# Performance work log

Hardware: AMD Instinct MI355X
Metric: run time of the kernel (lower is better)

Reference implementation:

```python
"""One layer of a bidirectional hybrid encoder trunk with parallel head groups.

Inputs:
  x : (BATCH, SEQ, D_MODEL) float32 residual stream
  p : (DEPTH, BATCH, SEQ, PLE_DIM) float32 per-layer input embeddings
  plus per-layer parameters stacked on a leading DEPTH axis.
Output: (BATCH, SEQ, D_MODEL).

Per layer: h_n = RMSNorm(h); one combined input projection of h_n is split into
  [attention q | k | v | attention gate | SSM input u | SSM gate].
  Group A: 8-head / 2-kv-head grouped-query attention, per-head RMS-normalised
    q and k, 2-D axial rotary positions (row = t // GRID_W, col = t % GRID_W),
    bidirectional, evaluated in 128-query blocks; output * silu(gate_A).
  Group B: bidirectional S5-style complex-diagonal SSM, 64 channel groups of 16
    channels, each group driving a 64-dim complex state (MIMO), ZOH discretised,
    forward + backward associative scans summed, y = Re(C x) + D u, then
    GELU + GLU; output * silu(gate_B).
  Concatenate both groups -> single output projection -> residual add.
  Per-layer embedding: h += sigmoid(RMSNorm(h) W_g) * (p[i] W_p).
Final RMSNorm.
"""
import jax, jax.numpy as jnp
from jax import lax
import numpy as np

D_MODEL = 2048
BATCH = 2
SEQ = 4096
DEPTH = 1

GRID_W = 64
PLE_DIM = 256
D_ATTN = 1024
N_HEADS = 8
N_KV_HEADS = 2
HEAD_DIM = D_ATTN // N_HEADS
ROPE_THETA = 10000.0
Q_BLOCK = 128
D_SSM = 1024
SSM_GROUP = 16
N_SSM_GROUPS = D_SSM // SSM_GROUP
SSM_STATE = 64
DT_MIN = 0.001
DT_MAX = 0.1
D_MIX = D_ATTN + D_SSM
D_KV = N_KV_HEADS * HEAD_DIM
IN_SPLITS = (D_ATTN, D_KV, D_KV, D_ATTN, D_SSM, D_SSM)
D_IN = sum(IN_SPLITS)
EPS = 1e-6


def rms_norm(x, g):
    xf = x.astype(jnp.float32)
    y = xf * lax.rsqrt(jnp.mean(xf * xf, axis=-1, keepdims=True) + EPS)
    return (y * g.astype(jnp.float32)).astype(x.dtype)


def _rotate(x, ang):
    x1, x2 = jnp.split(x, 2, axis=-1)
    c = jnp.cos(ang)[None, :, None, :]
    s = jnp.sin(ang)[None, :, None, :]
    return jnp.concatenate([x1 * c - x2 * s, x2 * c + x1 * s], axis=-1)


def axial_rope(x, ang_row, ang_col):
    xf = x.astype(jnp.float32)
    half = x.shape[-1] // 2
    out = jnp.concatenate([_rotate(xf[..., :half], ang_row),
                           _rotate(xf[..., half:], ang_col)], axis=-1)
    return out.astype(x.dtype)


def grid_angles(L):
    rows_n = L // GRID_W
    rows = jnp.repeat(jnp.arange(rows_n), GRID_W).astype(jnp.float32)
    cols = jnp.tile(jnp.arange(GRID_W), rows_n).astype(jnp.float32)
    n_freq = HEAD_DIM // 4
    inv_freq = ROPE_THETA ** (-jnp.arange(n_freq, dtype=jnp.float32) / n_freq)
    return rows[:, None] * inv_freq[None, :], cols[:, None] * inv_freq[None, :]


def block_attention(q, k, v):
    bsz, L, H, Dh = q.shape
    kv = k.shape[2]
    rep = H // kv
    nb = L // Q_BLOCK
    scale = Dh ** -0.5
    qb = q.reshape(bsz, nb, Q_BLOCK, kv, rep, Dh).transpose(1, 0, 2, 3, 4, 5)

    def one_block(qblk):
        s = jnp.einsum('bqkrd,bskd->bkrqs', qblk, k).astype(jnp.float32) * scale
        pr = jax.nn.softmax(s, axis=-1).astype(v.dtype)
        return jnp.einsum('bkrqs,bskd->bqkrd', pr, v)

    o = lax.map(one_block, qb)
    return o.transpose(1, 0, 2, 3, 4, 5).reshape(bsz, L, H * Dh)


def _lin_combine(e1, e2):
    a1, b1 = e1
    a2, b2 = e2
    return a1 * a2, a2 * b1 + b2


def s5_bidirectional(u, a_re, a_im, log_dt, b_re, b_im, c_re, c_im, d):
    bsz, L, _ = u.shape
    ug = u.astype(jnp.float32).reshape(bsz, L, N_SSM_GROUPS, SSM_GROUP)
    uc = ug.astype(jnp.complex64)
    y = d.astype(jnp.float32).reshape(N_SSM_GROUPS, SSM_GROUP) * ug
    for direction in range(2):
        lam = lax.complex(jnp.minimum(a_re[direction].astype(jnp.float32), -1e-4),
                          a_im[direction].astype(jnp.float32))
        dt = jnp.exp(log_dt[direction].astype(jnp.float32))[:, None]
        lam_bar = jnp.exp(lam * dt)
        bmat = lax.complex(b_re[direction].astype(jnp.float32),
                           b_im[direction].astype(jnp.float32))
        b_bar = ((lam_bar - 1.0) / lam)[..., None] * bmat
        bu = jnp.einsum('blgh,gph->blgp', uc, b_bar)
        a = jnp.broadcast_to(lam_bar, bu.shape)
        _, xs = lax.associative_scan(_lin_combine, (a, bu), axis=1,
                                     reverse=(direction == 1))
        cmat = lax.complex(c_re[direction].astype(jnp.float32),
                           c_im[direction].astype(jnp.float32))
        y = y + jnp.real(jnp.einsum('blgp,ghp->blgh', xs, cmat))
    return y.reshape(bsz, L, D_SSM)


def setup_inputs(seed: int = 0) -> dict:
    key = jax.random.key(seed)
    ks = jax.random.split(key, 24)
    f32 = jnp.float32
    G, P, H = N_SSM_GROUPS, SSM_STATE, SSM_GROUP
    nrm = lambda k, shape, s: jax.random.normal(k, shape, f32) * s
    x = jax.random.normal(ks[0], (BATCH, SEQ, D_MODEL), f32)
    p = jax.random.normal(ks[1], (DEPTH, BATCH, SEQ, PLE_DIM), f32)
    norm_mix = 1.0 + nrm(ks[2], (DEPTH, D_MODEL), 0.02)
    w_in = nrm(ks[3], (DEPTH, D_MODEL, D_IN), D_MODEL ** -0.5)
    q_norm = 1.0 + nrm(ks[4], (DEPTH, HEAD_DIM), 0.02)
    k_norm = 1.0 + nrm(ks[5], (DEPTH, HEAD_DIM), 0.02)
    ssm_a_re = -0.5 + nrm(ks[6], (DEPTH, 2, G, P), 0.01)
    ssm_a_im = (np.pi * jnp.arange(P, dtype=f32))[None, None, None, :] + nrm(ks[7], (DEPTH, 2, G, P), 0.01)
    ssm_log_dt = jax.random.uniform(ks[8], (DEPTH, 2, G), f32,
                                    minval=float(np.log(DT_MIN)), maxval=float(np.log(DT_MAX)))
    ssm_b_re = nrm(ks[9], (DEPTH, 2, G, P, H), (0.5 / H) ** 0.5)
    ssm_b_im = nrm(ks[10], (DEPTH, 2, G, P, H), (0.5 / H) ** 0.5)
    ssm_c_re = nrm(ks[11], (DEPTH, 2, G, H, P), (0.5 / P) ** 0.5)
    ssm_c_im = nrm(ks[12], (DEPTH, 2, G, H, P), (0.5 / P) ** 0.5)
    ssm_d = nrm(ks[13], (DEPTH, D_SSM), 1.0)
    w_glu = nrm(ks[14], (DEPTH, D_SSM, 2 * D_SSM), D_SSM ** -0.5)
    b_glu = nrm(ks[15], (DEPTH, 2 * D_SSM), 0.01)
    w_out = nrm(ks[16], (DEPTH, D_MIX, D_MODEL), D_MIX ** -0.5)
    norm_ple = 1.0 + nrm(ks[17], (DEPTH, D_MODEL), 0.02)
    w_ple_gate = nrm(ks[18], (DEPTH, D_MODEL, D_MODEL), D_MODEL ** -0.5)
    w_ple_proj = nrm(ks[19], (DEPTH, PLE_DIM, D_MODEL), PLE_DIM ** -0.5)
    norm_final = 1.0 + nrm(ks[20], (D_MODEL,), 0.02)
    return {"x": x, "p": p, "norm_mix": norm_mix, "w_in": w_in,
            "q_norm": q_norm, "k_norm": k_norm,
            "ssm_a_re": ssm_a_re, "ssm_a_im": ssm_a_im, "ssm_log_dt": ssm_log_dt,
            "ssm_b_re": ssm_b_re, "ssm_b_im": ssm_b_im,
            "ssm_c_re": ssm_c_re, "ssm_c_im": ssm_c_im, "ssm_d": ssm_d,
            "w_glu": w_glu, "b_glu": b_glu, "w_out": w_out,
            "norm_ple": norm_ple, "w_ple_gate": w_ple_gate, "w_ple_proj": w_ple_proj,
            "norm_final": norm_final}


def reference(x, p, norm_mix, w_in, q_norm, k_norm, ssm_a_re, ssm_a_im, ssm_log_dt,
              ssm_b_re, ssm_b_im, ssm_c_re, ssm_c_im, ssm_d, w_glu, b_glu, w_out,
              norm_ple, w_ple_gate, w_ple_proj, norm_final):
    bsz, L, _ = x.shape
    ang_row, ang_col = grid_angles(L)
    split_idx = list(np.cumsum(IN_SPLITS)[:-1])
    h = x
    for i in range(DEPTH):
        hn = rms_norm(h, norm_mix[i])
        z = hn @ w_in[i]
        q, k, v, gate_a, u, gate_s = jnp.split(z, split_idx, axis=-1)

        q = q.reshape(bsz, L, N_HEADS, HEAD_DIM)
        k = k.reshape(bsz, L, N_KV_HEADS, HEAD_DIM)
        v = v.reshape(bsz, L, N_KV_HEADS, HEAD_DIM)
        q = axial_rope(rms_norm(q, q_norm[i]), ang_row, ang_col)
        k = axial_rope(rms_norm(k, k_norm[i]), ang_row, ang_col)
        y_attn = block_attention(q, k, v) * jax.nn.silu(gate_a)

        y_ssm = s5_bidirectional(u, ssm_a_re[i], ssm_a_im[i], ssm_log_dt[i],
                                 ssm_b_re[i], ssm_b_im[i], ssm_c_re[i], ssm_c_im[i],
                                 ssm_d[i])
        y_ssm = jax.nn.gelu(y_ssm).astype(x.dtype)
        glu = y_ssm @ w_glu[i] + b_glu[i]
        y_ssm = glu[..., :D_SSM] * jax.nn.sigmoid(glu[..., D_SSM:])
        y_ssm = y_ssm * jax.nn.silu(gate_s)

        h = h + jnp.concatenate([y_attn, y_ssm], axis=-1) @ w_out[i]

        gate = jax.nn.sigmoid(rms_norm(h, norm_ple[i]) @ w_ple_gate[i])
        h = h + gate * (p[i] @ w_ple_proj[i])
    return rms_norm(h, norm_final)
```

## Files before the change

### kernel.hip

```cpp
#include <hip/hip_runtime.h>
#include <hip/hip_cooperative_groups.h>
#include <cstdio>
#include <cstdint>
namespace cg = cooperative_groups;

#define LAS __attribute__((address_space(3)))
typedef unsigned short bf16_t;
typedef short bf16x8 __attribute__((ext_vector_type(8)));
typedef short s16x4 __attribute__((ext_vector_type(4)));
typedef float f32x4 __attribute__((ext_vector_type(4)));
typedef float f32x16 __attribute__((ext_vector_type(16)));
typedef unsigned u32x4 __attribute__((ext_vector_type(4)));
typedef unsigned u32x2 __attribute__((ext_vector_type(2)));

constexpr int T = 8192, SEQ = 4096, DM = 2048, DIN = 4608, DATT = 1024, DKV = 256, DSSM = 1024, PLE = 256;
constexpr int NG = 64, NCH = T / 16;
constexpr float EPS = 1e-6f;
#ifndef PH_MASK
#define PH_MASK 0xff
#endif
#ifndef GLDS_AUX
#define GLDS_AUX 0
#endif
#ifndef REP_MASK
#define REP_MASK 0
#endif

constexpr size_t MiB = 1u << 20;
constexpr size_t WS_W1T = 1 * MiB, WS_WGLUT = 19 * MiB, WS_WOT = 23 * MiB, WS_WGT = 31 * MiB, WS_WPT = 39 * MiB;
constexpr size_t WS_ROPE = 40 * MiB, WS_RINV = 40 * MiB + 65536, WS_LB16 = 40 * MiB + 131072, WS_SSQ1 = 41 * MiB, WS_SSQ2 = 42 * MiB;
constexpr size_t WS_PB = 43 * MiB, WS_WIN = 47 * MiB, WS_WBIG = 55 * MiB;
constexpr size_t WS_XB = 71 * MiB;
constexpr size_t WS_Q = 103 * MiB, WS_K = 119 * MiB, WS_V = 123 * MiB, WS_GA = 127 * MiB, WS_GS = 143 * MiB;
constexpr size_t WS_UCAT = 159 * MiB;
constexpr size_t WS_YMIX = 191 * MiB, WS_YS = 223 * MiB, WS_END = 239 * MiB;

constexpr int RING_BYTES = 131072, XCH_OFF = RING_BYTES, R2_OFF = RING_BYTES + 4096, XBST_OFF = RING_BYTES + 8192, LDS_BYTES = 147456;
constexpr size_t WS_BAR = 65536, WS_CTL_BYTES = 131072;

struct Args {
    const float *x, *p, *norm_mix, *w_in, *q_norm, *k_norm, *a_re, *a_im, *log_dt, *b_re, *b_im, *c_re, *c_im, *ssm_d, *w_glu, *b_glu, *w_out, *norm_ple, *w_ple_gate, *w_ple_proj, *norm_final;
    float* out; unsigned char* ws;
};

typedef __bf16 bf16s_;
__device__ __forceinline__ unsigned f2bf(float f) { return (unsigned)__builtin_bit_cast(unsigned short, (bf16s_)f); }
typedef float f32x2_ __attribute__((ext_vector_type(2)));
typedef __bf16 bf16x2_ __attribute__((ext_vector_type(2)));
__device__ __forceinline__ unsigned pk2(float lo, float hi) { const f32x2_ v = {lo, hi}; return __builtin_bit_cast(unsigned, __builtin_convertvector(v, bf16x2_)); }
__device__ __forceinline__ float bf2f(unsigned short b) { return __builtin_bit_cast(float, (unsigned)b << 16); }
__device__ __forceinline__ float bflo(unsigned w) { return __builtin_bit_cast(float, w << 16); }
__device__ __forceinline__ float bfhi(unsigned w) { return __builtin_bit_cast(float, w & 0xffff0000u); }
__device__ __forceinline__ unsigned cvt_pk_bf16(float lo, float hi) { unsigned r; asm volatile("v_cvt_pk_bf16_f32 %0, %1, %2" : "=v"(r) : "v"(lo), "v"(hi)); return r; }
__device__ __forceinline__ float sigmoidf_(float v) { return __builtin_amdgcn_rcpf(1.f + __builtin_amdgcn_exp2f(-1.4426950408889634f * v)); }
__device__ __forceinline__ float siluf_(float v) { return v * __builtin_amdgcn_rcpf(1.f + __builtin_amdgcn_exp2f(-1.4426950408889634f * v)); }
__device__ __forceinline__ float gelu_tanh(float v) { const float t = (-1.5957691216057308f * 1.4426950408889634f) * (v + 0.044715f * v * v * v); return v * __builtin_amdgcn_rcpf(1.f + __builtin_amdgcn_exp2f(t)); }
template <int K> __device__ __forceinline__ float swz_xor(float v) { return __int_as_float(__builtin_amdgcn_ds_swizzle(__float_as_int(v), (K << 10) | 0x1f)); }
__device__ __forceinline__ float sum_xor32(float v) { auto rr = __builtin_amdgcn_permlane32_swap(__float_as_uint(v), __float_as_uint(v), false, false); return __uint_as_float(rr[0]) + __uint_as_float(rr[1]); }
__device__ __forceinline__ float wave_sum(float v) { v += swz_xor<1>(v); v += swz_xor<2>(v); v += swz_xor<4>(v); v += swz_xor<8>(v); v += swz_xor<16>(v); return sum_xor32(v); }
#define LDS_WAIT() asm volatile("s_waitcnt lgkmcnt(0)" ::: "memory")
__device__ __forceinline__ int lane_id_opaque() { int l = __builtin_amdgcn_mbcnt_hi(~0u, __builtin_amdgcn_mbcnt_lo(~0u, 0u)); asm volatile("" : "+v"(l)); return l; }

namespace pg8 {
constexpr int BM = 256, BK = 64, HALF = 128, HTB = HALF * BK * 2, NXCD = 8, WGM = 8;
__host__ __device__ __forceinline__ int lds_byte(int r, int c) { const int st = (r >> 4) * 2 + (c >> 5), rr = r & 15, cc = c & 31, ob = rr * 64 + cc * 2; return st * 1024 + (ob ^ (((ob >> 9) & 1) << 5)); }
__host__ __device__ __forceinline__ void stage_rc(int b, int& R, int& C) { const int st = b / 1024, sb = b % 1024, swz = sb ^ (((sb >> 9) & 1) << 5); R = (st >> 1) * 16 + swz / 64; C = (st & 1) * 32 + (swz % 64) / 2; }
__host__ __device__ __forceinline__ int perm32(int rho) { const int n = rho >> 4, i = rho & 15; return 8 * (i >> 2) + 4 * n + (i & 3); }

struct Unit { int pm, pn, z; };
struct Gemm { const bf16_t* A; const bf16_t* Bt; int K, lda, ldb; size_t zA, zB; };

struct StaticOrder {
    int nM, nN, nwg, G, c;
    __device__ void init(int M, int N, int G_, int c_) { nM = M / BM; nN = N / BM; nwg = nM * nN; G = G_; c = c_; }
    __device__ bool next(int i, Unit& u) const {
        const long L = (long)i * G + c; if (L >= nwg) return false;
        int wgid = (int)L; { const int q = nwg / NXCD, r = nwg % NXCD, xcd = wgid % NXCD, off = wgid / NXCD; wgid = (xcd < r ? xcd * (q + 1) : r * (q + 1) + (xcd - r) * q) + off; }
        const int nig = WGM * nN, gid = wgid / nig, fm = gid * WGM, gsz = (nM - fm) < WGM ? (nM - fm) : WGM;
        u.pm = fm + ((wgid % nig) % gsz); u.pn = (wgid % nig) / gsz; u.z = 0; return true;
    }
};
struct BatchOrder {
    int n, G, c;
    __device__ bool next(int i, Unit& u) const { const int L = i * G + c; if (L >= n) return false; u.z = L >> 1; u.pm = L & 1; u.pn = 0; return true; }
};

struct ListOrder {
    int L0, n, stride;
    __device__ bool next(int i, Unit& u) const { const int L = L0 + i * stride; if (L < 0 || L >= n) return false;
        const int x = L & 7, j = L >> 3; u.pm = 4 * x + (j >> 2); u.pn = j & 3; u.z = 0; return true; }
};
template <class Epi, class Sched, bool ALIGN_EPI>
__device__ __forceinline__ void gemm_phase(LAS unsigned char* lds, const Gemm g, const Sched& S, const Epi& E, const int wid) {
    const int lane = lane_id_opaque(), tid = wid * 64 + lane, wr = wid >> 2, wc = wid & 3, fr = lane & 15, fq = lane >> 4;
    const int K = g.K, nt = K / BK;
    unsigned voffA[2], voffB[2];
#pragma unroll
    for (int i = 0; i < 2; ++i) { int R, C; stage_rc(tid * 16 + i * 8192, R, C); const int Rb = (R & ~31) + perm32(R & 31);
        voffA[i] = (unsigned)(R * g.lda + C) * 2u; voffB[i] = (unsigned)(Rb * g.ldb + C) * 2u; }
    const size_t kstep = (size_t)(BK * 2);
    const size_t hstepA = (size_t)HALF * g.lda * 2, hstepB = (size_t)HALF * g.ldb * 2;
    const size_t tstepA = 2 * hstepA, tstepB = 2 * hstepB;
    const unsigned ldsw = (unsigned)wid * 1024u;
    const int aoff = lds_byte(wr * 64 + fr, fq * 8), boff = lds_byte(wc * 32 + fr, fq * 8);
#define PG8_SA(b, h) (((b) * 2 + (h)) * HTB)
#define PG8_SB(b, h) ((4 + (b) * 2 + (h)) * HTB)
#define PG8_STAGE(bufoff, gbase, voff) do { _Pragma("unroll") for (int _i = 0; _i < 2; ++_i) \
        __builtin_amdgcn_global_load_lds((const unsigned*)((const char*)(gbase) + (voff)[_i]), (LAS unsigned*)(lds + (bufoff) + ldsw + _i * 8192), 16, 0, GLDS_AUX); } while (0)
#define PG8_LDA(dst, b, h) do { _Pragma("unroll") for (int m = 0; m < 4; ++m) _Pragma("unroll") for (int k = 0; k < 2; ++k) dst[m][k] = *(const LAS bf16x8*)(lds + PG8_SA(b, h) + aoff + m * 2048 + k * 1024); } while (0)
#define PG8_LDB(dst, b, h) do { _Pragma("unroll") for (int n = 0; n < 2; ++n) _Pragma("unroll") for (int k = 0; k < 2; ++k) dst[n][k] = *(const LAS bf16x8*)(lds + PG8_SB(b, h) + boff + n * 2048 + k * 1024); } while (0)
#define PG8_MMA(ai, bj, At, Bt) do { __builtin_amdgcn_s_setprio(1); _Pragma("unroll") for (int m = 0; m < 4; ++m) _Pragma("unroll") for (int n = 0; n < 2; ++n) _Pragma("unroll") for (int k = 0; k < 2; ++k) \
        acc[ai][bj][m][n] = __builtin_amdgcn_mfma_f32_16x16x32_bf16(Bt[n][k], At[m][k], acc[ai][bj][m][n], 0, 0, 0); __builtin_amdgcn_s_setprio(0); } while (0)
#define PG8_WAIT_V(n) asm volatile("s_waitcnt vmcnt(" #n ")" ::: "memory")
#define PG8_WAIT_L(n) asm volatile("s_waitcnt lgkmcnt(" #n ")" ::: "memory")
#define PG8_BAR __builtin_amdgcn_s_barrier()
#define PG8_SCHED __builtin_amdgcn_sched_barrier(0)
    Unit cur, nxt; int ui = 0;
    if (!S.next(0, cur)) return;
    f32x4 acc[2][2][4][2];
#pragma unroll
    for (int a = 0; a < 2; ++a)
#pragma unroll
        for (int b = 0; b < 2; ++b)
#pragma unroll
            for (int m = 0; m < 4; ++m)
#pragma unroll
                for (int n = 0; n < 2; ++n) acc[a][b][m][n] = (f32x4){0.f, 0.f, 0.f, 0.f};
    bf16x8 At[4][2], B0[2][2], B1[2][2];
    const char* cA = (const char*)g.A + (size_t)cur.z * g.zA + (size_t)cur.pm * tstepA; const char* cB = (const char*)g.Bt + (size_t)cur.z * g.zB + (size_t)cur.pn * tstepB;
    PG8_STAGE(PG8_SB(0, 0), cB, voffB); PG8_STAGE(PG8_SB(0, 1), cB + hstepB, voffB); PG8_STAGE(PG8_SA(0, 0), cA, voffA); PG8_STAGE(PG8_SA(0, 1), cA + hstepA, voffA);
    if (wr == 1) PG8_BAR;
    PG8_WAIT_V(2); PG8_BAR;
    PG8_STAGE(PG8_SB(1, 0), cB + kstep, voffB); PG8_STAGE(PG8_SA(1, 0), cA + kstep, voffA); PG8_STAGE(PG8_SB(1, 1), cB + hstepB + kstep, voffB);
    PG8_WAIT_V(6); PG8_BAR;
    for (;;) {
        const bool has_next = S.next(ui + 1, nxt);
        const char* nA = has_next ? (const char*)g.A + (size_t)nxt.z * g.zA + (size_t)nxt.pm * tstepA : cA;
        const char* nB = has_next ? (const char*)g.Bt + (size_t)nxt.z * g.zB + (size_t)nxt.pn * tstepB : cB;
        for (int t = 0; t < nt; t += 2) {
            const bool last = (t == nt - 2);
            const char* a1 = cA + (size_t)(t + 1) * kstep;
            const char* a2 = last ? nA : cA + (size_t)(t + 2) * kstep; const char* b2 = last ? nB : cB + (size_t)(t + 2) * kstep;
            const char* a3 = a2 + kstep; const char* b3 = b2 + kstep;
            PG8_LDB(B0, 0, 0); PG8_LDB(B1, 0, 1); PG8_SCHED; PG8_LDA(At, 0, 0); PG8_STAGE(PG8_SA(1, 1), a1 + hstepA, voffA);
            PG8_WAIT_V(8); PG8_WAIT_L(0); PG8_BAR; PG8_MMA(0, 0, At, B0); PG8_MMA(0, 1, At, B1); PG8_BAR; PG8_SCHED;
            PG8_LDA(At, 0, 1); PG8_STAGE(PG8_SB(0, 0), b2, voffB); PG8_STAGE(PG8_SB(0, 1), b2 + hstepB, voffB); PG8_STAGE(PG8_SA(0, 0), a2, voffA);
            PG8_WAIT_V(8); PG8_WAIT_L(0); PG8_BAR; PG8_MMA(1, 0, At, B0); PG8_MMA(1, 1, At, B1); PG8_BAR; PG8_SCHED;
            PG8_LDB(B0, 1, 0); PG8_LDB(B1, 1, 1); PG8_SCHED; PG8_LDA(At, 1, 0); PG8_STAGE(PG8_SA(0, 1), a2 + hstepA, voffA);
            PG8_WAIT_V(8); PG8_WAIT_L(0); PG8_BAR; PG8_MMA(0, 0, At, B0); PG8_MMA(0, 1, At, B1); PG8_BAR; PG8_SCHED;
            PG8_LDA(At, 1, 1); PG8_STAGE(PG8_SB(1, 0), b3, voffB); PG8_STAGE(PG8_SB(1, 1), b3 + hstepB, voffB); PG8_STAGE(PG8_SA(1, 0), a3, voffA);
            PG8_WAIT_V(8); PG8_WAIT_L(0); PG8_BAR; PG8_MMA(1, 0, At, B0); PG8_MMA(1, 1, At, B1); PG8_BAR; PG8_SCHED;
        }
        if constexpr (ALIGN_EPI) { if (wr == 0) PG8_BAR; }
        if constexpr (!Epi::AFTER_DRAIN) E(acc, cur, wr, wc, fr, fq);
        if (!has_next) break;
#pragma unroll
        for (int a = 0; a < 2; ++a)
#pragma unroll
            for (int b = 0; b < 2; ++b)
#pragma unroll
                for (int m = 0; m < 4; ++m)
#pragma unroll
                    for (int n = 0; n < 2; ++n) acc[a][b][m][n] = (f32x4){0.f, 0.f, 0.f, 0.f};
        cur = nxt; cA = nA; cB = nB; ++ui;
        if constexpr (ALIGN_EPI) { if (wr == 1) PG8_BAR; }
    }
    PG8_WAIT_V(0);
    if constexpr (!ALIGN_EPI) { if (wr == 0) PG8_BAR; }
    PG8_BAR;
    if constexpr (Epi::AFTER_DRAIN) E.fused(acc, cur, wr, wc, lds, wid);
#undef PG8_SA
#undef PG8_SB
#undef PG8_STAGE
#undef PG8_LDA
#undef PG8_LDB
#undef PG8_MMA
#undef PG8_WAIT_V
#undef PG8_WAIT_L
#undef PG8_BAR
#undef PG8_SCHED
}

#define EPI_FOR_ROWS _Pragma("unroll") for (int ai = 0; ai < 2; ++ai) _Pragma("unroll") for (int m = 0; m < 4; ++m)
#define EPI_ROWDEF const int rit = ai * HALF + wr * 64 + m * 16 + fr; const int row = u.pm * BM + rit; (void)rit; (void)row;

struct Epi1 {
    static constexpr bool AFTER_DRAIN = false;
    const float* rinv; const float* qnw; const float* knw; const float2* rope;
    bf16_t *Q, *Kb, *Vb, *GA, *GS, *UCAT; LAS float* xch; int pn0;
    __device__ __forceinline__ void operator()(const f32x4 (&acc)[2][2][4][2], const Unit& u, int wr, int wc, int, int) const {
        const int l_ = lane_id_opaque(), fr = l_ & 15, fq = l_ >> 4;
        const int pn = u.pn + pn0;
        if (pn <= 4) {
            float ss[2][4], rv[2][4];
            EPI_FOR_ROWS { EPI_ROWDEF const float r = rinv[row]; rv[ai][m] = r; float s = 0.f;
#pragma unroll
                for (int bj = 0; bj < 2; ++bj)
#pragma unroll
                    for (int n = 0; n < 2; ++n) { const f32x4 v = acc[ai][bj][m][n] * r; s += (v[0] * v[0] + v[1] * v[1]) + (v[2] * v[2] + v[3] * v[3]); }
                s += swz_xor<16>(s); s = sum_xor32(s); ss[ai][m] = s;
                if (fq == 0) xch[wc * 256 + rit] = s; }
            LDS_WAIT(); __builtin_amdgcn_s_barrier(); asm volatile("" ::: "memory");
            const int half = wc & 1, hd = wc >> 1;
            const float* nw = (pn < 4 ? qnw : knw) + 64 * half + 8 * fq;
            float w1[8], w2[8];
#pragma unroll
            for (int i = 0; i < 8; ++i) { w1[i] = nw[i]; w2[i] = nw[32 + i]; }
            EPI_FOR_ROWS { EPI_ROWDEF const float tot = ss[ai][m] + xch[(wc ^ 1) * 256 + rit];
                const float sc = rv[ai][m] * rsqrtf(tot * (1.f / 128.f) + EPS);
                const int t = row & (SEQ - 1); const int pos = half ? (t & 63) : (t >> 6);
                const float2* rp = rope + pos * 32 + 8 * fq;
                float o1[8], o2[8];
#pragma unroll
                for (int n = 0; n < 2; ++n)
#pragma unroll
                    for (int e = 0; e < 4; ++e) { const int i = 4 * n + e; const float2 cs = rp[i];
                        const float x1 = acc[ai][0][m][n][e] * sc * w1[i], x2 = acc[ai][1][m][n][e] * sc * w2[i];
                        o1[i] = x1 * cs.x - x2 * cs.y; o2[i] = x2 * cs.x + x1 * cs.y; }
                bf16_t* dst = (pn < 4) ? Q + (size_t)row * DATT + (2 * pn + hd) * 128 + 64 * half + 8 * fq : Kb + (size_t)row * DKV + hd * 128 + 64 * half + 8 * fq;
                u32x4 a; a.x = pk2(o1[0], o1[1]); a.y = pk2(o1[2], o1[3]); a.z = pk2(o1[4], o1[5]); a.w = pk2(o1[6], o1[7]);
                u32x4 b; b.x = pk2(o2[0], o2[1]); b.y = pk2(o2[2], o2[3]); b.z = pk2(o2[4], o2[5]); b.w = pk2(o2[6], o2[7]);
                *(u32x4*)dst = a; *(u32x4*)(dst + 32) = b; }
        } else {
            const int lg0 = 4 * (wc >> 1) + 2 * (wc & 1);
            EPI_FOR_ROWS { EPI_ROWDEF const float r = rinv[row];
#pragma unroll
                for (int bj = 0; bj < 2; ++bj) { const int L = 256 * pn + 32 * (lg0 + bj) + 8 * fq;
                    f32x4 v0 = acc[ai][bj][m][0] * r, v1 = acc[ai][bj][m][1] * r; bf16_t* dst;
                    if (pn == 5) dst = Vb + (size_t)row * DKV + (L - 1280);
                    else if (pn < 10) dst = GA + (size_t)row * DATT + (L - 1536);
                    else if (pn < 14) { const int Lu = L - 2560; dst = UCAT + ((size_t)(Lu >> 4) * NCH + (row >> 4)) * 512 + (row & 15) * 16 + (Lu & 15); }
                    else dst = GS + (size_t)row * DSSM + (L - 3584);
                    if ((pn >= 6 && pn < 10) || pn >= 14) {
#pragma unroll
                        for (int e = 0; e < 4; ++e) { v0[e] = siluf_(v0[e]); v1[e] = siluf_(v1[e]); } }
                    u32x4 w; w.x = pk2(v0[0], v0[1]); w.y = pk2(v0[2], v0[3]); w.z = pk2(v1[0], v1[1]); w.w = pk2(v1[2], v1[3]);
                    *(u32x4*)dst = w; } }
        }
    }
};
struct EpiS1 {
    static constexpr bool AFTER_DRAIN = true;
    const float* lb16; bf16_t* UCAT;
    __device__ __forceinline__ void operator()(const f32x4 (&)[2][2][4][2], const Unit&, int, int, int, int) const {}
    __device__ __forceinline__ void fused(const f32x4 (&acc)[2][2][4][2], const Unit& u, int wr, int wc, LAS unsigned char* lds, int wid) const {
        const int l_ = lane_id_opaque(), fr = l_ & 15, fq = l_ >> 4;
        LAS float* Tl = (LAS float*)lds;
#pragma unroll
        for (int d = 0; d < 2; ++d) {
            EPI_FOR_ROWS { const int rit = ai * HALF + wr * 64 + m * 16 + fr; LAS float* rp = Tl + rit * 128 + wc * 32 + 8 * fq;
                *(LAS f32x4*)rp = acc[ai][d][m][0]; *(LAS f32x4*)(rp + 4) = acc[ai][d][m][1]; }
            LDS_WAIT(); __builtin_amdgcn_s_barrier(); asm volatile("" ::: "memory");
            {
                const int p = l_; const float lr = lb16[((u.z * 2 + d) * 64 + p) * 2], li = lb16[((u.z * 2 + d) * 64 + p) * 2 + 1];
                LAS float* SEG = (LAS float*)(lds + XCH_OFF);
                float xr = 0.f, xi = 0.f;
#pragma unroll 8
                for (int i = 0; i < 32; ++i) { const int cc = wid * 32 + i, c = d ? 255 - cc : cc;
                    const float sr = Tl[c * 128 + p], si = Tl[c * 128 + 64 + p];
                    Tl[c * 128 + p] = xr; Tl[c * 128 + 64 + p] = xi;
                    const float nr = lr * xr - li * xi + sr; xi = lr * xi + li * xr + si; xr = nr; }
                SEG[(wid * 64 + p) * 2] = xr; SEG[(wid * 64 + p) * 2 + 1] = xi;
                LDS_WAIT(); __builtin_amdgcn_s_barrier(); asm volatile("" ::: "memory");
                float l32r = lr, l32i = li;
#pragma unroll
                for (int q = 0; q < 5; ++q) { const float t = l32r * l32r - l32i * l32i; l32i = 2.f * l32r * l32i; l32r = t; }
                float er = 0.f, ei = 0.f;
                for (int j = 0; j < wid; ++j) { const float tr = SEG[(j * 64 + p) * 2], ti = SEG[(j * 64 + p) * 2 + 1];
                    const float nr = l32r * er - l32i * ei + tr; ei = l32r * ei + l32i * er + ti; er = nr; }
#pragma unroll 8
                for (int i = 0; i < 32; ++i) { const int cc = wid * 32 + i, c = d ? 255 - cc : cc;
                    const float tr = Tl[c * 128 + p] + er, ti = Tl[c * 128 + 64 + p] + ei;
                    Tl[c * 128 + p] = __uint_as_float(pk2(tr, ti));
                    const float nr = lr * er - li * ei; ei = lr * ei + li * er; er = nr; }
            }
            LDS_WAIT(); __builtin_amdgcn_s_barrier(); asm volatile("" ::: "memory");
            {   bf16_t* ub = UCAT + ((size_t)u.z * NCH + u.pm * 256) * 512 + 256 + d * 128;
#pragma unroll
                for (int i = 0; i < 8; ++i) { const int q = wid * 64 + l_ + 512 * i, r = q >> 4, c8 = (q & 15) * 8;
                    *(u32x4*)(ub + (size_t)r * 512 + c8) = *(const LAS u32x4*)((LAS bf16_t*)(Tl + r * 128) + c8); } }
            LDS_WAIT(); __builtin_amdgcn_s_barrier(); asm volatile("" ::: "memory");
        }
    }
};
struct EpiS2 {
    static constexpr bool AFTER_DRAIN = false;
    bf16_t* YS;
    __device__ __forceinline__ void operator()(const f32x4 (&acc)[2][2][4][2], const Unit& u, int wr, int wc, int, int) const {
        const int l_ = lane_id_opaque(), fr = l_ & 15, fq = l_ >> 4;
        EPI_FOR_ROWS { EPI_ROWDEF
#pragma unroll
            for (int bj = 0; bj < 2; ++bj) { const int c = bj * HALF + wc * 32 + 8 * fq; const int j = c >> 4, h0 = c & 15;
                const f32x4 v0 = acc[ai][bj][m][0], v1 = acc[ai][bj][m][1];
                u32x4 w; w.x = pk2(gelu_tanh(v0[0]), gelu_tanh(v0[1])); w.y = pk2(gelu_tanh(v0[2]), gelu_tanh(v0[3])); w.z = pk2(gelu_tanh(v1[0]), gelu_tanh(v1[1])); w.w = pk2(gelu_tanh(v1[2]), gelu_tanh(v1[3]));
                *(u32x4*)(YS + ((size_t)row * 16 + j) * DSSM + u.z * 16 + h0) = w; } }
    }
};
struct EpiGlu {
    static constexpr bool AFTER_DRAIN = false;
    const float* bglu; const bf16_t* GS; bf16_t* YMIX;
    __device__ __forceinline__ void operator()(const f32x4 (&acc)[2][2][4][2], const Unit& u, int wr, int wc, int, int) const {
        const int l_ = lane_id_opaque(), fr = l_ & 15, fq = l_ >> 4;
        const int a0 = 128 * u.pn + 32 * wc + 8 * fq;
        float bv[8], bg[8];
#pragma unroll
        for (int i = 0; i < 8; ++i) { bv[i] = bglu[a0 + i]; bg[i] = bglu[1024 + a0 + i]; }
        u32x4 gsv[2][4];
        EPI_FOR_ROWS { EPI_ROWDEF gsv[ai][m] = __builtin_nontemporal_load((const u32x4*)(GS + (size_t)row * DSSM + a0)); }
        EPI_FOR_ROWS { EPI_ROWDEF const u32x4 gs = gsv[ai][m];
            float o[8];
#pragma unroll
            for (int n = 0; n < 2; ++n)
#pragma unroll
                for (int e = 0; e < 4; ++e) { const int i = 4 * n + e; o[i] = (acc[ai][0][m][n][e] + bv[i]) * sigmoidf_(acc[ai][1][m][n][e] + bg[i]); }
            o[0] *= bflo(gs.x); o[1] *= bfhi(gs.x); o[2] *= bflo(gs.y); o[3] *= bfhi(gs.y); o[4] *= bflo(gs.z); o[5] *= bfhi(gs.z); o[6] *= bflo(gs.w); o[7] *= bfhi(gs.w);
            u32x4 w; w.x = pk2(o[0], o[1]); w.y = pk2(o[2], o[3]); w.z = pk2(o[4], o[5]); w.w = pk2(o[6], o[7]);
            *(u32x4*)(YMIX + (size_t)row * DM + 1024 + a0) = w; }
    }
};
struct EpiBf {
    static constexpr bool AFTER_DRAIN = false;
    bf16_t* O; int ldc;
    __device__ __forceinline__ void operator()(const f32x4 (&acc)[2][2][4][2], const Unit& u, int wr, int wc, int, int) const {
// ... 337 lines not shown
}
__device__ __forceinline__ void xcd_barrier_complete(unsigned* bar, unsigned x, unsigned& nloc, unsigned& nx) {
    const unsigned G = gridDim.x * gridDim.y * gridDim.z;
    unsigned sum, cnt, mine, sp = 0u;
    for (;;) {
        sum = 0u; cnt = 0u; mine = 0u;
#pragma unroll
        for (unsigned j = 0; j < 16; ++j) { const unsigned c = xb_ld(&bar[XB_XCNT(j)]); sum += c; cnt += (c > 0u) ? 1u : 0u; mine = (j == x) ? c : mine; }
        if (sum == G) break;
        __builtin_amdgcn_s_sleep(1);
        if ((++sp & 255u) == 0u) { if (xb_ld(&bar[XB_TMO])) break; if (sp > XB_SPIN_CAP) { atomicAdd(&bar[XB_TMO], 1u); break; } }
    }
    nloc = mine > 0u ? mine : 1u; nx = cnt > 0u ? cnt : 1u;
}
__device__ __forceinline__ void xcd_barrier(const XcdBarrier& b, bool leader) {
    asm volatile("s_waitcnt vmcnt(0)" ::: "memory");
    __syncthreads();
    if (leader) {
        unsigned* bar = b.bar;
        __builtin_amdgcn_s_waitcnt(0);
        unsigned nloc = b.st[0], nx = b.st[1];
        if (nloc == 0u) { xcd_barrier_complete(bar, b.x, nloc, nx); b.st[0] = nloc; b.st[1] = nx; }
        const unsigned old = xb_add(&bar[XB_XSUB(b.x)], 1u);
        const unsigned gen = old / nloc;
        if (old + 1u == (gen + 1u) * nloc) {
            __builtin_amdgcn_fence(__ATOMIC_RELEASE, "agent");
            asm volatile("s_waitcnt vmcnt(0)" ::: "memory");
            const unsigned og = xb_add(&bar[XB_TOP], 1u);
            const unsigned tg = og / nx;
            if (og + 1u == (tg + 1u) * nx) xb_add(&bar[XB_TOPGEN], 1u);
            else XB_SPIN(xb_ld(&bar[XB_TOPGEN]) == tg, bar);
            __builtin_amdgcn_fence(__ATOMIC_ACQUIRE, "agent");
            xb_add(&bar[XB_XGEN(b.x)], 1u);
            asm volatile("s_waitcnt vmcnt(0)" ::: "memory");
        } else {
            XB_SPIN(xb_ld(&bar[XB_XGEN(b.x)]) == gen, bar);
            __builtin_amdgcn_fence(__ATOMIC_ACQUIRE, "agent");
            asm volatile("s_waitcnt vmcnt(0)" ::: "memory");
        }
    }
    __syncthreads();
}

__global__ void __launch_bounds__(512, 2) fwd_kernel(Args a) {
    extern __shared__ __attribute__((aligned(16))) unsigned char lds_raw[];
    LAS unsigned char* lds = (LAS unsigned char*)lds_raw;
    cg::grid_group grid = cg::this_grid();
    const int wave = __builtin_amdgcn_readfirstlane(threadIdx.x >> 6);
    const bool leader = (wave == 0) && (lane_id_opaque() == 0);
    volatile LAS unsigned* xst = (volatile LAS unsigned*)(lds + XBST_OFF);
    if (leader) { xst[0] = 0u; xst[1] = 0u; }
    __syncthreads();
    if (a.ws == nullptr) grid.sync();
    const XcdBarrier xbar = xcd_barrier_post((unsigned*)(a.ws + WS_BAR), xst, leader);
#define GRID_SYNC() xcd_barrier(xbar, (wave == 0) && (lane_id_opaque() == 0))
#define LANE_IDS const int lane = lane_id_opaque(), tid = wave * 64 + lane; (void)tid;
    const int G = gridDim.x, bid = blockIdx.x;
    unsigned char* ws = a.ws;
    bf16_t* W1T = (bf16_t*)(ws + WS_W1T); bf16_t* WGLUT = (bf16_t*)(ws + WS_WGLUT); bf16_t* WOT = (bf16_t*)(ws + WS_WOT); bf16_t* WGT = (bf16_t*)(ws + WS_WGT); bf16_t* WPT = (bf16_t*)(ws + WS_WPT);
    float2* ROPE = (float2*)(ws + WS_ROPE); float* RINV = (float*)(ws + WS_RINV); float* LB16 = (float*)(ws + WS_LB16); float* SSQ1 = (float*)(ws + WS_SSQ1); float* SSQ2 = (float*)(ws + WS_SSQ2);
    bf16_t* PB = (bf16_t*)(ws + WS_PB); bf16_t* WIN = (bf16_t*)(ws + WS_WIN); bf16_t* WBIG = (bf16_t*)(ws + WS_WBIG);
    bf16_t* XB = (bf16_t*)(ws + WS_XB); bf16_t* HB = (bf16_t*)(ws + WS_XB);
    bf16_t* Q = (bf16_t*)(ws + WS_Q); bf16_t* KB = (bf16_t*)(ws + WS_K); bf16_t* VB = (bf16_t*)(ws + WS_V); bf16_t* GA = (bf16_t*)(ws + WS_GA); bf16_t* GS = (bf16_t*)(ws + WS_GS);
    bf16_t* UCAT = (bf16_t*)(ws + WS_UCAT); bf16_t* PPB = (bf16_t*)(ws + WS_UCAT); bf16_t* YMIX = (bf16_t*)(ws + WS_YMIX); bf16_t* YS = (bf16_t*)(ws + WS_YS);

#pragma unroll
    for (int rep_ = 0; rep_ < 1 + ((REP_MASK >> 0) & 1); ++rep_) { LANE_IDS
        const int gw = bid * 8 + wave, NGW = G * 8;
        LAS float* scr = (LAS float*)(lds + wave * 16384);
        constexpr int I1 = 32 * 144, I2 = 16 * 64, I3 = 32 * 64, I4 = 32 * 64, I5 = 4 * 64, NIT = I1 + I2 + I3 + I4 + I5;
        auto item_desc = [&](int r) -> TrItem {
            if (r < I1) { const int kb = r / 144, lgg = r % 144, pn = lgg >> 3, lg = lgg & 7, wtg = pn * 8 + 4 * (lg & 1) + 2 * (lg >> 2) + ((lg >> 1) & 1);
                return TrItem{a.w_in, W1T, a.norm_mix, DM, DIN, wtg * 32, kb * 64, lgg * 32}; } r -= I1;
            if (r < I2) { const int kb = r / 64, lgg = r % 64, l2 = lgg & 31, wtg = (l2 >> 2) * 8 + 4 * (lgg >> 5) + (l2 & 3);
                return TrItem{a.w_glu, WGLUT, nullptr, DSSM, 2 * DSSM, wtg * 32, kb * 64, lgg * 32}; } r -= I2;
            if (r < I3) { const int kb = r / 64, lgg = r % 64; return TrItem{a.w_out, WOT, nullptr, DM, DM, lgg * 32, kb * 64, lgg * 32}; } r -= I3;
            if (r < I4) { const int kb = r / 64, lgg = r % 64; return TrItem{a.w_ple_gate, WGT, a.norm_ple, DM, DM, lgg * 32, kb * 64, lgg * 32}; } r -= I4;
            const int kb = r / 64, lgg = r % 64; return TrItem{a.w_ple_proj, WPT, nullptr, PLE, DM, lgg * 32, kb * 64, lgg * 32};
        };
#pragma unroll
        for (int rq_ = 0; rq_ < 1 + ((REP_MASK >> 8) & 1); ++rq_)
        for (int it = gw; it < NIT; it += 2 * NGW) {
            const bool two = it + NGW < NIT;
            const TrItem dA = item_desc(it), dB = item_desc(two ? it + NGW : it);
            float vA[32], vB[32];
            p0_tr_load(dA, vA, lane); if (two) p0_tr_load(dB, vB, lane);
            p0_tr_store(dA, vA, scr, lane); if (two) p0_tr_store(dB, vB, scr, lane);
        }
#pragma unroll
        for (int rq_ = 0; rq_ < 1 + ((REP_MASK >> 9) & 1); ++rq_)
        for (int m = gw; m < T; m += 2 * NGW) {
            const int m2 = m + NGW; const bool two = m2 < T;
            const f32x4* xr = (const f32x4*)(a.x + (size_t)m * DM) + lane; const f32x4* xr2 = (const f32x4*)(a.x + (size_t)(two ? m2 : m) * DM) + lane;
            f32x4 v[8], w2[8]; float s = 0.f, s2 = 0.f;
#pragma unroll
            for (int j = 0; j < 8; ++j) v[j] = __builtin_nontemporal_load(xr + 64 * j);
#pragma unroll
            for (int j = 0; j < 8; ++j) w2[j] = __builtin_nontemporal_load(xr2 + 64 * j);
#pragma unroll
            for (int j = 0; j < 8; ++j) { s += (v[j][0] * v[j][0] + v[j][1] * v[j][1]) + (v[j][2] * v[j][2] + v[j][3] * v[j][3]); s2 += (w2[j][0] * w2[j][0] + w2[j][1] * w2[j][1]) + (w2[j][2] * w2[j][2] + w2[j][3] * w2[j][3]); }
            s = wave_sum(s); s2 = wave_sum(s2);
            if (lane == 0) { RINV[m] = rsqrtf(s * (1.f / DM) + EPS); if (two) RINV[m2] = rsqrtf(s2 * (1.f / DM) + EPS); }
            u32x2* o = (u32x2*)(XB + (size_t)m * DM) + lane; u32x2* o2 = (u32x2*)(XB + (size_t)m2 * DM) + lane;
#pragma unroll
            for (int j = 0; j < 8; ++j) { u32x2 w; w.x = pk2(v[j][0], v[j][1]); w.y = pk2(v[j][2], v[j][3]); o[64 * j] = w; }
            if (two) {
#pragma unroll
                for (int j = 0; j < 8; ++j) { u32x2 w; w.x = pk2(w2[j][0], w2[j][1]); w.y = pk2(w2[j][2], w2[j][3]); o2[64 * j] = w; } }
        }
        for (int i = bid * 512 + tid; i < T * PLE / 4; i += G * 512) { const f32x4 v = __builtin_nontemporal_load((const f32x4*)a.p + i); u32x2 w; w.x = pk2(v[0], v[1]); w.y = pk2(v[2], v[3]); ((u32x2*)PB)[i] = w; }
        for (int i = bid * 512 + tid; i < 2048; i += G * 512) { const int pos = i >> 5, f = i & 31; const float inv = powf(10000.f, -(float)f / 32.f); float sn, cs; sincosf((float)pos * inv, &sn, &cs); ROPE[i] = make_float2(cs, sn); }
    GRID_SYNC(); }


    if constexpr ((REP_MASK >> 10) & 1) { GRID_SYNC(); GRID_SYNC(); GRID_SYNC(); GRID_SYNC(); }
#pragma unroll
    for (int rep_ = 0; rep_ < 1 + ((REP_MASK >> 1) & 1); ++rep_) { LANE_IDS
        { pg8::Gemm g{XB, W1T, DM, DM, DM, 0, 0}; pg8::StaticOrder S; S.init(T, 14 * 256, G, bid);
          pg8::Epi1 E{RINV, a.q_norm, a.k_norm, ROPE, Q, KB, VB, GA, GS, UCAT, (LAS float*)(lds + XCH_OFF), 0};
          pg8::gemm_phase<pg8::Epi1, pg8::StaticOrder, true>(lds, g, S, E, wave); }
        __syncthreads();
        for (int gi = bid - (G - NG); gi >= 0 && gi < NG; gi += NG) ssm_tables(a, gi, lds, tid);
    GRID_SYNC(); }

#pragma unroll
    for (int rep_ = 0; rep_ < 1 + ((REP_MASK >> 2) & 1); ++rep_) {
#pragma unroll
        for (int rq_ = 0; rq_ < 2; ++rq_) {
        if (bid < 2 * NG) { if (rq_ == 1 && !((REP_MASK >> 6) & 1)) break;
            pg8::BatchOrder S{2 * NG, G, bid};
            { pg8::Gemm g{UCAT, WIN, 256, 512, 256, (size_t)NCH * 512 * 2, (size_t)256 * 256 * 2};
              pg8::EpiS1 E{LB16, UCAT}; pg8::gemm_phase<pg8::EpiS1, pg8::BatchOrder, true>(lds, g, S, E, wave); }
            asm volatile("s_waitcnt vmcnt(0)\n\tbuffer_inv sc1\n\ts_waitcnt vmcnt(0)" ::: "memory"); __syncthreads();
            { pg8::Gemm g{UCAT, WBIG, 512, 512, 512, (size_t)NCH * 512 * 2, (size_t)256 * 512 * 2};
              pg8::EpiS2 E{YS}; pg8::gemm_phase<pg8::EpiS2, pg8::BatchOrder, true>(lds, g, S, E, wave); }
        } else { if (rq_ == 1 && !((REP_MASK >> 11) & 1)) break;
            pg8::Gemm g{XB, W1T + (size_t)14 * 256 * DM, DM, DM, DM, 0, 0}; pg8::ListOrder S{bid - 2 * NG, 128, G};
            pg8::Epi1 E{RINV, a.q_norm, a.k_norm, ROPE, Q, KB, VB, GA, GS, UCAT, (LAS float*)(lds + XCH_OFF), 14};
            pg8::gemm_phase<pg8::Epi1, pg8::ListOrder, true>(lds, g, S, E, wave);
        }
        __syncthreads(); }
#pragma unroll
        for (int rq_ = 0; rq_ < 1 + ((REP_MASK >> 7) & 1); ++rq_)
        for (int un = bid; un < 256; un += G) {
            const int x = un & 7, jj = un >> 3, b = x >> 2, kvh = (x >> 1) & 1, idx = (x & 1) * 32 + jj, h = kvh * 4 + (idx >> 4), qb = idx & 15;
            const size_t tok0 = (size_t)b * SEQ + qb * 256;
            att::attn_dense_body(Q + tok0 * DATT + h * 128, KB + (size_t)b * SEQ * DKV + kvh * 128, VB + (size_t)b * SEQ * DKV + kvh * 128,
                                 GA + tok0 * DATT + h * 128, YMIX + tok0 * DM + h * 128, SEQ, (char*)lds_raw, wave);
        }
    GRID_SYNC(); }

#pragma unroll
    for (int rep_ = 0; rep_ < 1 + ((REP_MASK >> 3) & 1); ++rep_) {
        { pg8::Gemm g{YS, WGLUT, DSSM, DSSM, DSSM, 0, 0}; pg8::StaticOrder S; S.init(T, 2 * DSSM, G, bid);
          pg8::EpiGlu E{a.b_glu, GS, YMIX}; pg8::gemm_phase<pg8::EpiGlu, pg8::StaticOrder, true>(lds, g, S, E, wave); }
        __syncthreads();
        { pg8::Gemm g{PB, WPT, PLE, PLE, PLE, 0, 0}; pg8::StaticOrder S; S.init(T, DM, G, bid);
          pg8::EpiBf E{PPB, DM}; pg8::gemm_phase<pg8::EpiBf, pg8::StaticOrder, true>(lds, g, S, E, wave); }
    GRID_SYNC(); }


#pragma unroll
    for (int rep_ = 0; rep_ < 1 + ((REP_MASK >> 4) & 1); ++rep_) {
        pg8::Gemm g{YMIX, WOT, DM, DM, DM, 0, 0}; pg8::StaticOrder S; S.init(T, DM, G, bid);
        pg8::EpiOut E{a.x, a.out, HB, SSQ1}; pg8::gemm_phase<pg8::EpiOut, pg8::StaticOrder, true>(lds, g, S, E, wave);
    GRID_SYNC(); }


    { LANE_IDS
        pg8::StaticOrder S; S.init(T, DM, G, bid); pg8::Unit u0;
        LAS float* r2 = (LAS float*)(lds + R2_OFF);
        if (S.next(0, u0) && tid < 256) { const float* sp = SSQ1 + (size_t)(u0.pm * 256 + tid) * 32; float s = 0.f;
#pragma unroll
            for (int i = 0; i < 8; ++i) { const f32x4 v = ((const f32x4*)sp)[i]; s += (v[0] + v[1]) + (v[2] + v[3]); }
            r2[tid] = rsqrtf(s * (1.f / DM) + EPS); }
        __syncthreads();
        pg8::Gemm g{HB, WGT, DM, DM, DM, 0, 0};
        pg8::EpiGate E{a.out, PPB, SSQ2, (unsigned*)ws, a.norm_final, r2, HB}; pg8::gemm_phase<pg8::EpiGate, pg8::StaticOrder, true>(lds, g, S, E, wave);
    }
}

extern "C" void kernel_launch(void* const* d_in, const int* in_sizes, int n_in, void* d_out, int out_size, void* d_ws, size_t ws_size, hipStream_t stream) {
    static int grid = 0;
    if (grid == 0) {
        if (n_in != 21 || in_sizes[0] != T * DM || out_size != T * DM || ws_size < WS_END) { fprintf(stderr, "kernel_launch: unexpected shapes (n_in %d, in0 %d, out %d, ws %zu)\n", n_in, n_in > 0 ? in_sizes[0] : -1, out_size, ws_size); grid = -1; return; }
        int dev = 0, cus = 0, per_cu = 0;
        hipGetDevice(&dev); hipDeviceGetAttribute(&cus, hipDeviceAttributeMultiprocessorCount, dev);
        if (hipFuncSetAttribute((const void*)fwd_kernel, hipFuncAttributeMaxDynamicSharedMemorySize, LDS_BYTES) != hipSuccess) { fprintf(stderr, "kernel_launch: hipFuncSetAttribute failed\n"); grid = -1; return; }
        hipOccupancyMaxActiveBlocksPerMultiprocessor(&per_cu, (const void*)fwd_kernel, 512, LDS_BYTES);
        (void)hipGetLastError();
        if (per_cu < 1) fprintf(stderr, "kernel_launch: occupancy query reports %d blocks per CU\n", per_cu);
        grid = cus > 256 ? 256 : cus;
    }
    if (grid < 0) return;
    Args a{};
    const float** f = (const float**)&a;
    for (int i = 0; i < 21; ++i) f[i] = (const float*)d_in[i];
    a.out = (float*)d_out; a.ws = (unsigned char*)d_ws;
    if (hipMemsetAsync(d_ws, 0, WS_CTL_BYTES, stream) != hipSuccess) { fprintf(stderr, "kernel_launch: hipMemsetAsync failed\n"); return; }
    void* args[] = {&a};
    hipError_t e = hipLaunchCooperativeKernel((const void*)fwd_kernel, dim3(grid), dim3(512), args, LDS_BYTES, stream);
    if (e != hipSuccess) fprintf(stderr, "kernel_launch: cooperative launch failed: %s (grid %d)\n", hipGetErrorString(e), grid);
}
```

Before: 596.2 us.

## Fuse GLU and PLE-projection GEMMs into one pipelined two-tile phase

Adds a gemm_phase2 that runs two GEMM tiles back to back in one software pipeline, prefetching the second GEMM's first K-slices while the first finishes. The GLU GEMM and the per-layer-embedding projection GEMM now share this phase, replacing two separate phases and the __syncthreads between them, which removes the pipeline drain and refill plus the barrier. It assumes each block gets exactly one unit, reusing the same unit indices for both GEMMs, which only holds when the tile counts match the grid size.

```diff
diff --git a/kernel.hip b/kernel.hip
--- a/kernel.hip
+++ b/kernel.hip
@@ -169,6 +169,100 @@
     if constexpr (!ALIGN_EPI) { if (wr == 0) PG8_BAR; }
     PG8_BAR;
     if constexpr (Epi::AFTER_DRAIN) E.fused(acc, cur, wr, wc, lds, wid);
+#undef PG8_SA
+#undef PG8_SB
+#undef PG8_STAGE
+#undef PG8_LDA
+#undef PG8_LDB
+#undef PG8_MMA
+#undef PG8_WAIT_V
+#undef PG8_WAIT_L
+#undef PG8_BAR
+#undef PG8_SCHED
+}
+
+template <class EpiA, class EpiB>
+__device__ __forceinline__ void gemm_phase2(LAS unsigned char* lds, const Gemm g0, const Unit u0, const EpiA& E0, const Gemm g1, const Unit u1, const EpiB& E1, const int wid) {
+    const int lane = lane_id_opaque(), tid = wid * 64 + lane, wr = wid >> 2, wc = wid & 3, fr = lane & 15, fq = lane >> 4;
+    unsigned vA0[2], vB0[2], vA1[2], vB1[2];
+#pragma unroll
+    for (int i = 0; i < 2; ++i) { int R, C; stage_rc(tid * 16 + i * 8192, R, C); const int Rb = (R & ~31) + perm32(R & 31);
+        vA0[i] = (unsigned)(R * g0.lda + C) * 2u; vB0[i] = (unsigned)(Rb * g0.ldb + C) * 2u; vA1[i] = (unsigned)(R * g1.lda + C) * 2u; vB1[i] = (unsigned)(Rb * g1.ldb + C) * 2u; }
+    const size_t kstep = (size_t)(BK * 2);
+    const size_t hA0 = (size_t)HALF * g0.lda * 2, hB0 = (size_t)HALF * g0.ldb * 2, hA1 = (size_t)HALF * g1.lda * 2, hB1 = (size_t)HALF * g1.ldb * 2;
+    const unsigned ldsw = (unsigned)wid * 1024u;
+    const int aoff = lds_byte(wr * 64 + fr, fq * 8), boff = lds_byte(wc * 32 + fr, fq * 8);
+#define PG8_SA(b, h) (((b) * 2 + (h)) * HTB)
+#define PG8_SB(b, h) ((4 + (b) * 2 + (h)) * HTB)
+#define PG8_STAGE(bufoff, gbase, voff) do { _Pragma("unroll") for (int _i = 0; _i < 2; ++_i) \
+        __builtin_amdgcn_global_load_lds((const unsigned*)((const char*)(gbase) + (voff)[_i]), (LAS unsigned*)(lds + (bufoff) + ldsw + _i * 8192), 16, 0, 0); } while (0)
+#define PG8_LDA(dst, b, h) do { _Pragma("unroll") for (int m = 0; m < 4; ++m) _Pragma("unroll") for (int k = 0; k < 2; ++k) dst[m][k] = *(const LAS bf16x8*)(lds + PG8_SA(b, h) + aoff + m * 2048 + k * 1024); } while (0)
+#define PG8_LDB(dst, b, h) do { _Pragma("unroll") for (int n = 0; n < 2; ++n) _Pragma("unroll") for (int k = 0; k < 2; ++k) dst[n][k] = *(const LAS bf16x8*)(lds + PG8_SB(b, h) + boff + n * 2048 + k * 1024); } while (0)
+#define PG8_MMA(ai, bj, At, Bt) do { __builtin_amdgcn_s_setprio(1); _Pragma("unroll") for (int m = 0; m < 4; ++m) _Pragma("unroll") for (int n = 0; n < 2; ++n) _Pragma("unroll") for (int k = 0; k < 2; ++k) \
+        acc[ai][bj][m][n] = __builtin_amdgcn_mfma_f32_16x16x32_bf16(Bt[n][k], At[m][k], acc[ai][bj][m][n], 0, 0, 0); __builtin_amdgcn_s_setprio(0); } while (0)
+#define PG8_WAIT_V(n) asm volatile("s_waitcnt vmcnt(" #n ")" ::: "memory")
+#define PG8_WAIT_L(n) asm volatile("s_waitcnt lgkmcnt(" #n ")" ::: "memory")
+#define PG8_BAR __builtin_amdgcn_s_barrier()
+#define PG8_SCHED __builtin_amdgcn_sched_barrier(0)
+    f32x4 acc[2][2][4][2];
+#pragma unroll
+    for (int a = 0; a < 2; ++a)
+#pragma unroll
+        for (int b = 0; b < 2; ++b)
+#pragma unroll
+            for (int m = 0; m < 4; ++m)
+#pragma unroll
+                for (int n = 0; n < 2; ++n) acc[a][b][m][n] = (f32x4){0.f, 0.f, 0.f, 0.f};
+    bf16x8 At[4][2], B0[2][2], B1[2][2];
+    const char* A0 = (const char*)g0.A + (size_t)u0.pm * 2 * hA0; const char* Bp0 = (const char*)g0.Bt + (size_t)u0.pn * 2 * hB0;
+    const char* A1 = (const char*)g1.A + (size_t)u1.pm * 2 * hA1; const char* Bp1 = (const char*)g1.Bt + (size_t)u1.pn * 2 * hB1;
+    PG8_STAGE(PG8_SB(0, 0), Bp0, vB0); PG8_STAGE(PG8_SB(0, 1), Bp0 + hB0, vB0); PG8_STAGE(PG8_SA(0, 0), A0, vA0); PG8_STAGE(PG8_SA(0, 1), A0 + hA0, vA0);
+    if (wr == 1) PG8_BAR;
+    PG8_WAIT_V(2); PG8_BAR;
+    PG8_STAGE(PG8_SB(1, 0), Bp0 + kstep, vB0); PG8_STAGE(PG8_SA(1, 0), A0 + kstep, vA0); PG8_STAGE(PG8_SB(1, 1), Bp0 + hB0 + kstep, vB0);
+    PG8_WAIT_V(6); PG8_BAR;
+#pragma unroll
+    for (int ui = 0; ui < 2; ++ui) {
+        const char* cA = ui == 0 ? A0 : A1; const char* cB = ui == 0 ? Bp0 : Bp1;
+        const size_t hAc = ui == 0 ? hA0 : hA1, hBc = ui == 0 ? hB0 : hB1;
+        const int nt = (ui == 0 ? g0.K : g1.K) / BK;
+        unsigned vAc[2], vBc[2];
+#pragma unroll
+        for (int i = 0; i < 2; ++i) { vAc[i] = ui == 0 ? vA0[i] : vA1[i]; vBc[i] = ui == 0 ? vB0[i] : vB1[i]; }
+        for (int t = 0; t < nt; t += 2) {
+            const bool last = (t == nt - 2);
+            const char* a1 = cA + (size_t)(t + 1) * kstep;
+            const char* a2 = last ? A1 : cA + (size_t)(t + 2) * kstep; const char* b2 = last ? Bp1 : cB + (size_t)(t + 2) * kstep;
+            const char* a3 = a2 + kstep; const char* b3 = b2 + kstep;
+            const size_t hA2 = last ? hA1 : hAc, hB2 = last ? hB1 : hBc;
+            unsigned vA2[2], vB2[2];
+#pragma unroll
+            for (int i = 0; i < 2; ++i) { vA2[i] = last ? vA1[i] : vAc[i]; vB2[i] = last ? vB1[i] : vBc[i]; }
+            PG8_LDB(B0, 0, 0); PG8_LDB(B1, 0, 1); PG8_SCHED; PG8_LDA(At, 0, 0); PG8_STAGE(PG8_SA(1, 1), a1 + hAc, vAc);
+            PG8_WAIT_V(8); PG8_WAIT_L(0); PG8_BAR; PG8_MMA(0, 0, At, B0); PG8_MMA(0, 1, At, B1); PG8_BAR; PG8_SCHED;
+            PG8_LDA(At, 0, 1); PG8_STAGE(PG8_SB(0, 0), b2, vB2); PG8_STAGE(PG8_SB(0, 1), b2 + hB2, vB2); PG8_STAGE(PG8_SA(0, 0), a2, vA2);
+            PG8_WAIT_V(8); PG8_WAIT_L(0); PG8_BAR; PG8_MMA(1, 0, At, B0); PG8_MMA(1, 1, At, B1); PG8_BAR; PG8_SCHED;
+            PG8_LDB(B0, 1, 0); PG8_LDB(B1, 1, 1); PG8_SCHED; PG8_LDA(At, 1, 0); PG8_STAGE(PG8_SA(0, 1), a2 + hA2, vA2);
+            PG8_WAIT_V(8); PG8_WAIT_L(0); PG8_BAR; PG8_MMA(0, 0, At, B0); PG8_MMA(0, 1, At, B1); PG8_BAR; PG8_SCHED;
+            PG8_LDA(At, 1, 1); PG8_STAGE(PG8_SB(1, 0), b3, vB2); PG8_STAGE(PG8_SB(1, 1), b3 + hB2, vB2); PG8_STAGE(PG8_SA(1, 0), a3, vA2);
+            PG8_WAIT_V(8); PG8_WAIT_L(0); PG8_BAR; PG8_MMA(1, 0, At, B0); PG8_MMA(1, 1, At, B1); PG8_BAR; PG8_SCHED;
+        }
+        if (wr == 0) PG8_BAR;
+        if (ui == 0) {
+            E0(acc, u0, wr, wc, fr, fq);
+#pragma unroll
+            for (int a = 0; a < 2; ++a)
+#pragma unroll
+                for (int b = 0; b < 2; ++b)
+#pragma unroll
+                    for (int m = 0; m < 4; ++m)
+#pragma unroll
+                        for (int n = 0; n < 2; ++n) acc[a][b][m][n] = (f32x4){0.f, 0.f, 0.f, 0.f};
+            if (wr == 1) PG8_BAR;
+        } else E1(acc, u1, wr, wc, fr, fq);
+    }
+    PG8_WAIT_V(0);
+    PG8_BAR;
 #undef PG8_SA
 #undef PG8_SB
 #undef PG8_STAGE
@@ -812,13 +906,12 @@
 
 #pragma unroll
     for (int rep_ = 0; rep_ < 1 + ((REP_MASK >> 3) & 1); ++rep_) {
-        { pg8::Gemm g{YS, WGLUT, DSSM, DSSM, DSSM, 0, 0}; pg8::StaticOrder S; S.init(T, 2 * DSSM, G, bid);
-          pg8::EpiGlu E{a.b_glu, GS, YMIX}; pg8::gemm_phase<pg8::EpiGlu, pg8::StaticOrder, true>(lds, g, S, E, wave); }
-        __syncthreads();
-        { pg8::Gemm g{PB, WPT, PLE, PLE, PLE, 0, 0}; pg8::StaticOrder S; S.init(T, DM, G, bid);
-          pg8::EpiBf E{PPB, DM}; pg8::gemm_phase<pg8::EpiBf, pg8::StaticOrder, true>(lds, g, S, E, wave); }
+        { pg8::StaticOrder S; S.init(T, 2 * DSSM, G, bid); pg8::Unit ua, ub;
+          if (S.next(0, ua)) { ub = ua;
+            pg8::Gemm ga{YS, WGLUT, DSSM, DSSM, DSSM, 0, 0}; pg8::EpiGlu Ea{a.b_glu, GS, YMIX};
+            pg8::Gemm gb{PB, WPT, PLE, PLE, PLE, 0, 0}; pg8::EpiBf Eb{PPB, DM};
+            pg8::gemm_phase2<pg8::EpiGlu, pg8::EpiBf>(lds, ga, ua, Ea, gb, ub, Eb, wave); } }
     GRID_SYNC(); }
-
 
 #pragma unroll
     for (int rep_ = 0; rep_ < 1 + ((REP_MASK >> 4) & 1); ++rep_) {
```

New measurement: 594.8 us. Within noise of the previous version (-0.2%).
